# Kernel tuning notes

Hardware: AMD Instinct MI355X
Metric: run time of the kernel (lower is better)

Reference implementation:

```python
import numpy as np
import jax
import jax.numpy as jnp
from jax import lax

D_MODEL = 2048
BATCH = 1
SEQ = 8192
DEPTH = 1

HEAD_DIM = 128
N_HEADS = D_MODEL // HEAD_DIM
N_HEADS_DIL = (3 * N_HEADS) // 8
N_HEADS_NSA = N_HEADS - N_HEADS_DIL
NSA_KV_GROUPS = 2
NSA_GROUP = N_HEADS_NSA // NSA_KV_GROUPS
N_NSA_BRANCHES = 3
DIL_PAIRS = ((128, 1), (512, 4), (2048, 16))
CMP_BLOCK = 32
CMP_STRIDE = 16
CMP_HIDDEN = 256
SEL_BLOCK = 64
N_SELECT = 16
NSA_WINDOW = 512
D_FF = 5632
ROPE_THETA = 10000.0
QBLK = 128
LN_EPS = 1e-5
NEG = -1e30
FORCE_BONUS = 1e4

D_DIL = N_HEADS_DIL * HEAD_DIM
D_NSA = N_HEADS_NSA * HEAD_DIM
KV_W = NSA_KV_GROUPS * HEAD_DIM
IN_COLS = 3 * D_DIL + D_NSA + 6 * KV_W + N_HEADS_NSA * N_NSA_BRANCHES


def layer_norm(x, g, b):
    xf = x.astype(jnp.float32)
    mu = xf.mean(-1, keepdims=True)
    var = jnp.square(xf - mu).mean(-1, keepdims=True)
    y = (xf - mu) * lax.rsqrt(var + LN_EPS) * g.astype(jnp.float32) + b.astype(jnp.float32)
    return y.astype(x.dtype)


def swiglu(x, w1, w3, w2):
    return (jax.nn.silu(x @ w1) * (x @ w3)) @ w2


def rope_tables(pos_f):
    inv_freq = ROPE_THETA ** (-jnp.arange(0, HEAD_DIM, 2, dtype=jnp.float32) / HEAD_DIM)
    ang = pos_f.astype(jnp.float32)[..., None] * inv_freq
    return jnp.cos(ang), jnp.sin(ang)


def apply_rope(x, cos, sin):
    xf = x.astype(jnp.float32)
    x1, x2 = jnp.split(xf, 2, axis=-1)
    c, s = cos[:, :, None, :], sin[:, :, None, :]
    return jnp.concatenate([x1 * c - x2 * s, x2 * c + x1 * s], axis=-1).astype(x.dtype)


def masked_softmax(s, mask):
    s = jnp.where(mask, s.astype(jnp.float32), NEG)
    m = s.max(-1, keepdims=True)
    e = jnp.where(mask, jnp.exp(s - m), 0.0)
    return e / jnp.maximum(e.sum(-1, keepdims=True), 1e-30)


def banded_causal_attention(q, k, v, window):
    N, H, L, D = q.shape
    n_prev = -(-window // QBLK)
    nb = -(-L // QBLK)
    Lp = nb * QBLK
    qb = jnp.pad(q, ((0, 0), (0, 0), (0, Lp - L), (0, 0))).reshape(N, H, nb, QBLK, D)
    pad_kv = ((0, 0), (0, 0), (n_prev * QBLK, Lp - L), (0, 0))
    kb = jnp.pad(k, pad_kv).reshape(N, H, nb + n_prev, QBLK, D)
    vb = jnp.pad(v, pad_kv).reshape(N, H, nb + n_prev, QBLK, D)
    kband = jnp.concatenate([kb[:, :, j:j + nb] for j in range(n_prev + 1)], axis=3)
    vband = jnp.concatenate([vb[:, :, j:j + nb] for j in range(n_prev + 1)], axis=3)
    s = jnp.einsum('nhbqd,nhbkd->nhbqk', qb, kband).astype(jnp.float32) * (D ** -0.5)
    qpos = jnp.arange(nb)[:, None] * QBLK + jnp.arange(QBLK)[None, :]
    kpos = jnp.arange(nb)[:, None] * QBLK - n_prev * QBLK + jnp.arange((n_prev + 1) * QBLK)[None, :]
    dist = qpos[:, :, None] - kpos[:, None, :]
    mask = (dist >= 0) & (dist <= window) & (kpos[:, None, :] >= 0)
    s = jnp.where(mask, s, NEG)
    m = s.max(-1, keepdims=True)
    e = jnp.exp(s - m)
    l = e.sum(-1)
    o = jnp.einsum('nhbqk,nhbkd->nhbqd', e, vband) / l[..., None]
    lse = m[..., 0] + jnp.log(l)
    return o.reshape(N, H, Lp, D)[:, :, :L], lse.reshape(N, H, Lp)[:, :, :L]


def dilated_attention(q, k, v):
    B, S, H, D = q.shape
    outs, lses = [], []
    for window, dil in DIL_PAIRS:
        L = S // dil

        def to_sub(t):
            return t.reshape(B, L, dil, H, D).transpose(0, 2, 3, 1, 4).reshape(B * dil, H, L, D)

        o, lse = banded_causal_attention(to_sub(q), to_sub(k), to_sub(v), window // dil)
        outs.append(o.reshape(B, dil, H, L, D).transpose(0, 3, 1, 2, 4).reshape(B, S, H, D))
        lses.append(lse.reshape(B, dil, H, L).transpose(0, 3, 1, 2).reshape(B, S, H))
    w = jax.nn.softmax(jnp.stack(lses, 0), axis=0)
    return (w[..., None] * jnp.stack(outs, 0)).sum(0).astype(q.dtype)


def native_sparse_attention(q, kc_tok, vc_tok, ks, vs, kw, vw, gates, positions,
                            cmp_pe, cmp_w1, cmp_b1, cmp_w2, cmp_b2):
    B, S, HN, D = q.shape
    G, HG = NSA_KV_GROUPS, NSA_GROUP
    scale = D ** -0.5
    n_cmp = (S - CMP_BLOCK) // CMP_STRIDE + 1
    n_sel = S // SEL_BLOCK
    k_sel = min(N_SELECT, n_sel)
    nb = S // QBLK

    cidx = np.arange(n_cmp)[:, None] * CMP_STRIDE + np.arange(CMP_BLOCK)[None, :]

    def compress(tok, j):
        blk = tok[:, cidx] + cmp_pe[j][None, None, :, None, :]
        flat = blk.transpose(0, 1, 3, 2, 4).reshape(B, n_cmp, G, CMP_BLOCK * D)
        hdn = jax.nn.gelu(flat @ cmp_w1[j] + cmp_b1[j])
        return hdn @ cmp_w2[j] + cmp_b2[j]

    pos_c = (positions[:, cidx[:, 0]] + positions[:, cidx[:, -1]]).astype(jnp.float32) * 0.5
    cos_c, sin_c = rope_tables(pos_c)
    kc = apply_rope(compress(kc_tok, 0), cos_c, sin_c).transpose(0, 2, 1, 3)
    vc = compress(vc_tok, 1).transpose(0, 2, 1, 3)
    cmp_end = jnp.asarray(cidx[:, -1])

    c_lo, c_hi = cidx[:, 0][:, None], cidx[:, -1][:, None]
    s_lo = (np.arange(n_sel) * SEL_BLOCK)[None, :]
    overlap = jnp.asarray(((c_lo <= s_lo + SEL_BLOCK - 1) & (c_hi >= s_lo)).astype(np.float32))
    sel_start = jnp.arange(n_sel) * SEL_BLOCK

    ks_blocks = ks.transpose(0, 2, 1, 3).reshape(B, G, n_sel, SEL_BLOCK, D)
    vs_blocks = vs.transpose(0, 2, 1, 3).reshape(B, G, n_sel, SEL_BLOCK, D)
    pad_w = ((0, 0), (0, 0), (NSA_WINDOW, 0), (0, 0))
    kw_pad = jnp.pad(kw.transpose(0, 2, 1, 3), pad_w)
    vw_pad = jnp.pad(vw.transpose(0, 2, 1, 3), pad_w)
    qg = q.reshape(B, S, G, HG, D).transpose(0, 2, 3, 1, 4)
    gg = gates.reshape(B, S, G, HG, N_NSA_BRANCHES).transpose(0, 2, 3, 1, 4)
    gather_blocks = jax.vmap(jax.vmap(lambda kb, ix: kb[ix]))

    def block_fn(i):
        t0 = i * QBLK
        t = t0 + jnp.arange(QBLK)
        qb = lax.dynamic_slice_in_dim(qg, t0, QBLK, axis=3)
        gb = lax.dynamic_slice_in_dim(gg, t0, QBLK, axis=3)
        s = jnp.einsum('bghqd,bgnd->bghqn', qb, kc) * scale
        p_cmp = masked_softmax(s, cmp_end[None, :] <= t[:, None])
        o_cmp = jnp.einsum('bghqn,bgnd->bghqd', p_cmp, vc)
        imp = p_cmp.sum(2) @ overlap
        valid = sel_start[None, :] <= t[:, None]
        cur = t // SEL_BLOCK
        jj = jnp.arange(n_sel)[None, :]
        forced = (jj == 0) | (jj == cur[:, None]) | (jj == cur[:, None] - 1)
        score = jnp.where(valid, imp + jnp.where(forced, FORCE_BONUS, 0.0), NEG)
        _, sel = lax.top_k(score, k_sel)
        sel_valid = jnp.take_along_axis(jnp.broadcast_to(valid, score.shape), sel, axis=-1)
        ks_g = gather_blocks(ks_blocks, sel).reshape(B, G, QBLK, k_sel * SEL_BLOCK, D)
        vs_g = gather_blocks(vs_blocks, sel).reshape(B, G, QBLK, k_sel * SEL_BLOCK, D)
        kpos = sel[..., None] * SEL_BLOCK + jnp.arange(SEL_BLOCK)
        smask = (sel_valid[..., None] & (kpos <= t[:, None, None])).reshape(B, G, QBLK, k_sel * SEL_BLOCK)
        s = jnp.einsum('bghqd,bgqkd->bghqk', qb, ks_g) * scale
        p = masked_softmax(s, smask[:, :, None])
        o_slc = jnp.einsum('bghqk,bgqkd->bghqd', p, vs_g)
        kwb = lax.dynamic_slice_in_dim(kw_pad, t0, QBLK + NSA_WINDOW, axis=2)
        vwb = lax.dynamic_slice_in_dim(vw_pad, t0, QBLK + NSA_WINDOW, axis=2)
        kpos_w = t0 - NSA_WINDOW + jnp.arange(QBLK + NSA_WINDOW)
        dist = t[:, None] - kpos_w[None, :]
        wmask = (dist >= 0) & (dist < NSA_WINDOW) & (kpos_w[None, :] >= 0)
        s = jnp.einsum('bghqd,bgkd->bghqk', qb, kwb) * scale
        p = masked_softmax(s, wmask)
        o_win = jnp.einsum('bghqk,bgkd->bghqd', p, vwb)
        return gb[..., 0:1] * o_cmp + gb[..., 1:2] * o_slc + gb[..., 2:3] * o_win

    out = lax.map(block_fn, jnp.arange(nb))
    return out.transpose(1, 0, 4, 2, 3, 5).reshape(B, S, HN, D).astype(q.dtype)


def split_in_proj(proj):
    sizes = (D_DIL, D_DIL, D_DIL, D_NSA, KV_W, KV_W, KV_W, KV_W, KV_W, KV_W,
             N_HEADS_NSA * N_NSA_BRANCHES)
    offs = [int(o) for o in np.cumsum(sizes)[:-1]]
    return jnp.split(proj, offs, axis=-1)


def hybrid_mixer(h, cos, sin, positions, w_in, gate_b, cmp_pe, cmp_w1, cmp_b1, cmp_w2, cmp_b2, w_out):
    B, S, _ = h.shape
    proj = h @ w_in
    qa, ka, va, qn, kc, vc, ks, vs, kw, vw, g = split_in_proj(proj)

    def heads(t, n):
        return t.reshape(B, S, n, HEAD_DIM)

    out_a = dilated_attention(apply_rope(heads(qa, N_HEADS_DIL), cos, sin),
                              apply_rope(heads(ka, N_HEADS_DIL), cos, sin),
                              heads(va, N_HEADS_DIL))
    gates = jax.nn.sigmoid((g + gate_b).astype(jnp.float32)).reshape(B, S, N_HEADS_NSA, N_NSA_BRANCHES)
    out_b = native_sparse_attention(
        apply_rope(heads(qn, N_HEADS_NSA), cos, sin),
        heads(kc, NSA_KV_GROUPS), heads(vc, NSA_KV_GROUPS),
        apply_rope(heads(ks, NSA_KV_GROUPS), cos, sin), heads(vs, NSA_KV_GROUPS),
        apply_rope(heads(kw, NSA_KV_GROUPS), cos, sin), heads(vw, NSA_KV_GROUPS),
        gates, positions, cmp_pe, cmp_w1, cmp_b1, cmp_w2, cmp_b2)
    mixed = jnp.concatenate([out_a, out_b.astype(out_a.dtype)], axis=2).reshape(B, S, D_MODEL)
    return (mixed @ w_out).astype(h.dtype)


def setup_inputs(seed: int = 0) -> dict:
    key = jax.random.key(seed)
    ks = jax.random.split(key, 24)
    beta = (8.0 * DEPTH) ** -0.25
    nrm = jax.random.normal
    f32 = jnp.float32
    return {
        "x": nrm(ks[0], (BATCH, SEQ, D_MODEL), f32),
        "positions": jnp.broadcast_to(jnp.arange(SEQ, dtype=jnp.int32), (BATCH, SEQ)),
        "ln1_g": 1.0 + 0.02 * nrm(ks[1], (DEPTH, D_MODEL), f32),
        "ln1_b": 0.02 * nrm(ks[2], (DEPTH, D_MODEL), f32),
        "ffn1_w1": nrm(ks[3], (DEPTH, D_MODEL, D_FF), f32) * D_MODEL ** -0.5,
        "ffn1_w3": nrm(ks[4], (DEPTH, D_MODEL, D_FF), f32) * D_MODEL ** -0.5,
        "ffn1_w2": nrm(ks[5], (DEPTH, D_FF, D_MODEL), f32) * D_FF ** -0.5 * beta,
        "w_in": nrm(ks[6], (DEPTH, D_MODEL, IN_COLS), f32) * D_MODEL ** -0.5,
        "gate_b": 0.1 * nrm(ks[7], (DEPTH, N_HEADS_NSA * N_NSA_BRANCHES), f32),
        "cmp_pe": 0.1 * nrm(ks[8], (DEPTH, 2, CMP_BLOCK, HEAD_DIM), f32),
        "cmp_w1": nrm(ks[9], (DEPTH, 2, CMP_BLOCK * HEAD_DIM, CMP_HIDDEN), f32) * (CMP_BLOCK * HEAD_DIM) ** -0.5,
        "cmp_b1": 0.02 * nrm(ks[10], (DEPTH, 2, CMP_HIDDEN), f32),
# ... rest of the reference not shown
```

## Files before the change

### kernel.hip

```cpp
#include <hip/hip_runtime.h>
#include <hip/hip_cooperative_groups.h>
#include <cstdio>
#include <cstdint>
namespace cg = cooperative_groups;

#ifndef PROBE_REP_MASK
#define PROBE_REP_MASK 0
#endif
#ifndef N_LAUNCH_PER_PHASE
#define N_LAUNCH_PER_PHASE 0
#endif

#define LAS __attribute__((address_space(3)))
typedef unsigned short bf16_t;
typedef short bf16x8 __attribute__((ext_vector_type(8)));
typedef float f32x4 __attribute__((ext_vector_type(4)));
typedef float f32x2 __attribute__((ext_vector_type(2)));
typedef unsigned u32x4 __attribute__((ext_vector_type(4)));
typedef unsigned u32x2 __attribute__((ext_vector_type(2)));

constexpr int S = 8192, DM = 2048, DFF = 5632, HD = 128;
constexpr int NH_DIL = 6, NH_NSA = 10, NG = 2, HG = 5;
constexpr int D_DIL = 768, D_NSA = 1280;
constexpr int IN_COLS = 5150, IN_PAD = 5376;
// ... 539 lines not shown
            l = wave_sum(l);
            float os0 = 0.f, os1 = 0.f;
#pragma unroll
            for (int r = 0; r < 16; ++r) { const int j = __builtin_amdgcn_readfirstlane(sel[r]); if (j >= 0) { int cnt = t - 64 * j + 1; cnt = cnt > 64 ? 64 : cnt;
                for (int kk = 0; kk < cnt; ++kk) { const float pk = __uint_as_float(__builtin_amdgcn_readlane(__float_as_uint(ss[r]), kk));
                    const unsigned v = *(const unsigned*)(VS + ((size_t)g * S + 64 * j + kk) * 128 + 2 * lane); os0 += pk * bflo(v); os1 += pk * bfhi(v); } } }
            const float invs = 1.f / l;
            float sw[8]; float mw = -INFINITY;
#pragma unroll
            for (int it = 0; it < 8; ++it) { const int kp = t - 511 + lane + 64 * it; float v = -INFINITY; if (kp >= 0) v = dot128(qs, KW + ((size_t)g * S + kp) * 128); sw[it] = v; mw = fmaxf(mw, v); }
            mw = wave_max(mw);
            float lw = 0.f;
#pragma unroll
            for (int it = 0; it < 8; ++it) { const float e = fast_exp2(sw[it] - mw); sw[it] = e; lw += e; }
            lw = wave_sum(lw);
            float ow0 = 0.f, ow1 = 0.f;
#pragma unroll
            for (int it = 0; it < 8; ++it) { const int kp0 = t - 511 + 64 * it; int k0 = kp0 < 0 ? -kp0 : 0; k0 = k0 > 64 ? 64 : k0;
                for (int kk = k0; kk < 64; ++kk) { const float pk = __uint_as_float(__builtin_amdgcn_readlane(__float_as_uint(sw[it]), kk));
                    const unsigned v = *(const unsigned*)(VW + ((size_t)g * S + kp0 + kk) * 128 + 2 * lane); ow0 += pk * bflo(v); ow1 += pk * bfhi(v); } }
            const float invw = 1.f / lw;
            const float g0 = GT[(size_t)t * 32 + h * 3 + 0], g1 = GT[(size_t)t * 32 + h * 3 + 1], g2 = GT[(size_t)t * 32 + h * 3 + 2];
            const float r0 = g0 * oc0 + g1 * os0 * invs + g2 * ow0 * invw, r1 = g0 * oc1 + g1 * os1 * invs + g2 * ow1 * invw;
            *(unsigned*)(MX + (size_t)t * DM + D_DIL + h * 128 + 2 * lane) = pk2(r0, r1);
        }
        __syncthreads();
    }
}

namespace att {
typedef short s16x4 __attribute__((ext_vector_type(4)));
constexpr int KP = 272, VP = 288;
constexpr int KT_BYTES = 64 * KP, VT_BYTES = 64 * VP;
constexpr int L_K0 = 0, L_K1 = KT_BYTES, L_V0 = 2 * KT_BYTES, L_V1 = 2 * KT_BYTES + VT_BYTES;
constexpr int L_MISC = 73728;
constexpr int L_SLOT = 143360;
constexpr unsigned W_CAUSAL = 0x80000000u;
constexpr size_t OV_OD = 0, OV_LSE = 40 * MiB, OV_OC = 41 * MiB, OV_SEL = 82 * MiB;

struct TileSrc { const char* K; const char* V; size_t kst, vst; };

__device__ __forceinline__ void tile_load(u32x4 (&r)[4], const TileSrc& s, int key0, int tid) {
    const int k = tid >> 4, cc = (tid & 15) * 16;
    const char* kp = s.K + (size_t)(key0 + k) * s.kst + cc; const char* vp = s.V + (size_t)(key0 + k) * s.vst + cc;
    r[0] = *(const u32x4*)kp; r[1] = *(const u32x4*)(kp + 32 * s.kst); r[2] = *(const u32x4*)vp; r[3] = *(const u32x4*)(vp + 32 * s.vst);
}
__device__ __forceinline__ void tile_store(LAS unsigned char* lds, int buf, const u32x4 (&r)[4], int tid) {
    const int k = tid >> 4, cc = (tid & 15) * 16;
    const int lam = 16 * ((k >> 2) & 1) + 4 * ((k >> 3) & 3) + (k & 3);
    const int lv = (k & 16) + 8 * ((k >> 2) & 1) + 4 * ((k >> 3) & 1) + (k & 3);
    LAS unsigned char* Kt = lds + (buf ? L_K1 : L_K0); LAS unsigned char* Vt = lds + (buf ? L_V1 : L_V0);
    *(LAS u32x4*)(Kt + lam * KP + cc) = r[0]; *(LAS u32x4*)(Kt + (lam + 32) * KP + cc) = r[1];
    *(LAS u32x4*)(Vt + lv * VP + cc) = r[2]; *(LAS u32x4*)(Vt + (lv + 32) * VP + cc) = r[3];
}
struct QState { bf16x8 qf[4]; f32x4 o[8]; float m, l; };
__device__ __forceinline__ void q_reset(QState& st) {
#pragma unroll
    for (int i = 0; i < 8; ++i) st.o[i] = (f32x4){0.f, 0.f, 0.f, 0.f};
    st.m = -1e30f; st.l = 0.f;
}
__device__ __forceinline__ void q_load(QState& st, const bf16_t* qrow, int g) {
#pragma unroll
    for (int ds = 0; ds < 4; ++ds) st.qf[ds] = *(const bf16x8*)(qrow + 32 * ds + 8 * g);
    q_reset(st);
}
__device__ __forceinline__ void qk_tile(f32x4 (&s)[4], const LAS unsigned char* Kt, const QState& st, int c, int g) {
    const LAS unsigned char* kb = Kt + c * KP + g * 16;
#pragma unroll
    for (int T = 0; T < 4; ++T) { s[T] = (f32x4){0.f, 0.f, 0.f, 0.f};
#pragma unroll
        for (int ds = 0; ds < 4; ++ds) { const bf16x8 kf = *(const LAS bf16x8*)(kb + T * 16 * KP + ds * 64); s[T] = __builtin_amdgcn_mfma_f32_16x16x32_bf16(kf, st.qf[ds], s[T], 0, 0, 0); } }
}
__device__ __forceinline__ void mask_tile(f32x4 (&s)[4], int dq, unsigned W, bool en, int g) {
#pragma unroll
    for (int T = 0; T < 4; ++T)
#pragma unroll
        for (int r = 0; r < 4; ++r) { const int kt = 32 * (T >> 1) + 8 * g + 4 * (T & 1) + r; if (!(en && (unsigned)(dq - kt) < W)) s[T][r] = -INFINITY; }
}
__device__ __forceinline__ float group_max(float v) { v = fmaxf(v, __shfl_xor(v, 16)); v = fmaxf(v, __shfl_xor(v, 32)); return v; }
__device__ __forceinline__ float group_sum(float v) { v += __shfl_xor(v, 16); v += __shfl_xor(v, 32); return v; }
template <bool PV> __device__ __forceinline__ void softmax_online(f32x4 (&s)[4], QState& st) {
    float mx = -INFINITY;
#pragma unroll
    for (int T = 0; T < 4; ++T)
#pragma unroll
        for (int r = 0; r < 4; ++r) mx = fmaxf(mx, s[T][r]);
    mx = group_max(mx);
    const float mn = fmaxf(st.m, mx), alpha = fast_exp2(st.m - mn); st.m = mn;
    float sum = 0.f;
#pragma unroll
    for (int T = 0; T < 4; ++T)
#pragma unroll
        for (int r = 0; r < 4; ++r) { const float e = fast_exp2(s[T][r] - mn); s[T][r] = e; sum += e; }
    st.l = st.l * alpha + sum;
    if (PV) {
#pragma unroll
        for (int i = 0; i < 8; ++i) st.o[i] = st.o[i] * alpha;
    }
}
__device__ __forceinline__ s16x4 tr_read(const LAS unsigned char* p) { return __builtin_bit_cast(s16x4, __builtin_amdgcn_ds_read_tr16_b64_v4i16((LAS s16x4*)p)); }
__device__ __forceinline__ void pv_tile(const f32x4 (&s)[4], const LAS unsigned char* Vt, QState& st, int c, int g) {
    const LAS unsigned char* vb = Vt + (16 * (g >> 1) + 4 * (g & 1) + (c >> 2)) * VP + (c & 3) * 8;
#pragma unroll
    for (int ch = 0; ch < 2; ++ch) {
        u32x4 pw; pw.x = pg8::cvt_pk_bf16(s[2 * ch][0], s[2 * ch][1]); pw.y = pg8::cvt_pk_bf16(s[2 * ch][2], s[2 * ch][3]);
        pw.z = pg8::cvt_pk_bf16(s[2 * ch + 1][0], s[2 * ch + 1][1]); pw.w = pg8::cvt_pk_bf16(s[2 * ch + 1][2], s[2 * ch + 1][3]);
        const bf16x8 pf = __builtin_bit_cast(bf16x8, pw);
#pragma unroll
        for (int dt = 0; dt < 8; ++dt) {
            const s16x4 lo = tr_read(vb + ch * 32 * VP + dt * 32), hi = tr_read(vb + ch * 32 * VP + 8 * VP + dt * 32);
            const bf16x8 vf = (bf16x8){lo[0], lo[1], lo[2], lo[3], hi[0], hi[1], hi[2], hi[3]};
            st.o[dt] = __builtin_amdgcn_mfma_f32_16x16x32_bf16(vf, pf, st.o[dt], 0, 0, 0);
        }
    }
}
template <bool PV, class F>
__device__ __forceinline__ void attn_pass(LAS unsigned char* lds, const TileSrc& src, int t0, int t1, QState& st, const F& f, int tid, int c, int g) {
    if (t0 >= t1) return;
    u32x4 r[4];
    tile_load(r, src, 64 * t0, tid); tile_store(lds, 0, r, tid); __syncthreads();
    for (int t = t0; t < t1; ++t) {
        const int buf = (t - t0) & 1;
        if (t + 1 < t1) tile_load(r, src, 64 * (t + 1), tid);
        if (f.relevant(t)) {
            f32x4 s[4]; qk_tile(s, lds + (buf ? L_K1 : L_K0), st, c, g); mask_tile(s, f.dq(t), f.W(), f.en(t), g); softmax_online<PV>(s, st);
            if (PV) pv_tile(s, lds + (buf ? L_V1 : L_V0), st, c, g);
        }
        if (t + 1 < t1) tile_store(lds, buf ^ 1, r, tid);
        __syncthreads();
    }
}
__device__ __forceinline__ int next_unit(unsigned* ctr, LAS unsigned char* lds) {
    LAS int* slot = (LAS int*)(lds + L_SLOT);
    __syncthreads();
    if (threadIdx.x == 0) *slot = (int)atomicAdd(ctr, 1u);
    __syncthreads();
    return *slot;
}

struct DilF { int iq, iw;
    __device__ __forceinline__ bool relevant(int t) const { return 64 * t <= iw + 15 && 64 * t + 63 >= iw - 128; }
    __device__ __forceinline__ int dq(int t) const { return iq - 64 * t; }
    __device__ __forceinline__ unsigned W() const { return 129u; }
    __device__ __forceinline__ bool en(int) const { return true; } };
__device__ __forceinline__ void dil_unit(const Params& p, LAS unsigned char* lds, int u) {
    const int tid = threadIdx.x, lane = tid & 63, wave = __builtin_amdgcn_readfirstlane(tid >> 6), c = lane & 15, g = lane >> 4;
    const int cfg = u / 384, v = u % 384, h = v % NH_DIL, rb = v / NH_DIL;
    const int dil = cfg == 0 ? 1 : (cfg == 1 ? 4 : 16), nb = (S / dil) / 128, r = rb / nb, b = rb % nb;
    unsigned char* ws = p.ws;
    const int iw = 128 * b + 16 * wave, iq = iw + c, tok = dil * iq + r;
    QState st; q_load(st, (const bf16_t*)(ws + OFF_QA) + (size_t)tok * D_DIL + h * 128, g);
    TileSrc src{(const char*)(ws + OFF_KA) + ((size_t)r * D_DIL + h * 128) * 2, (const char*)(ws + OFF_VA) + ((size_t)r * D_DIL + h * 128) * 2, (size_t)dil * D_DIL * 2, (size_t)dil * D_DIL * 2};
    DilF f{iq, iw};
    attn_pass<true>(lds, src, b == 0 ? 0 : 2 * (b - 1), 2 * b + 2, st, f, tid, c, g);
    const float lt = group_sum(st.l), inv = 1.f / lt;
    bf16_t* od = (bf16_t*)(ws + OFF_HID + OV_OD) + ((size_t)cfg * S + tok) * D_DIL + h * 128 + 4 * g;
#pragma unroll
    for (int dt = 0; dt < 8; ++dt) { u32x2 w; w.x = pg8::cvt_pk_bf16(st.o[dt][0] * inv, st.o[dt][1] * inv); w.y = pg8::cvt_pk_bf16(st.o[dt][2] * inv, st.o[dt][3] * inv); *(u32x2*)(od + 16 * dt) = w; }
    if (g == 0) ((float*)(ws + OFF_HID + OV_LSE))[((size_t)cfg * S + tok) * 8 + h] = st.m + __log2f(lt);
}
__device__ __forceinline__ void dil_merge(const Params& p) {
    unsigned char* ws = p.ws;
    const bf16_t* OD = (const bf16_t*)(ws + OFF_HID + OV_OD); const float* LSE = (const float*)(ws + OFF_HID + OV_LSE); bf16_t* MX = (bf16_t*)(ws + OFF_XB);
    const int gt = blockIdx.x * NTHREADS + threadIdx.x, GT_ = gridDim.x * NTHREADS;
    for (int i = gt; i < S * NH_DIL * 16; i += GT_) {
        const int ch = i & 15, th = i >> 4, h = th % NH_DIL, t = th / NH_DIL;
        const float l0 = LSE[((size_t)0 * S + t) * 8 + h], l1 = LSE[((size_t)1 * S + t) * 8 + h], l2 = LSE[((size_t)2 * S + t) * 8 + h];
        const float mx = fmaxf(l0, fmaxf(l1, l2)); float w0 = fast_exp2(l0 - mx), w1 = fast_exp2(l1 - mx), w2 = fast_exp2(l2 - mx);
        const float inv = 1.f / (w0 + w1 + w2); w0 *= inv; w1 *= inv; w2 *= inv;
        const size_t off = (size_t)t * D_DIL + h * 128 + 8 * ch;
        const u32x4 a = *(const u32x4*)(OD + off), b = *(const u32x4*)(OD + (size_t)S * D_DIL + off), cc = *(const u32x4*)(OD + (size_t)2 * S * D_DIL + off);
        u32x4 o;
#pragma unroll
        for (int e = 0; e < 4; ++e) o[e] = pk2(w0 * bflo(a[e]) + w1 * bflo(b[e]) + w2 * bflo(cc[e]), w0 * bfhi(a[e]) + w1 * bfhi(b[e]) + w2 * bfhi(cc[e]));
// ... 26 lines not shown
            const bf16x8 bfr = *(const LAS bf16x8*)(Ach + c * AP + (32 * ks + 8 * g4) * 2);
#pragma unroll
            for (int nn = 0; nn < 2; ++nn) { const bf16x8 afr = *(const bf16x8*)(W1T + (size_t)(32 * wave + 16 * nn + c) * 4096 + 512 * kc + 32 * ks + 8 * g4);
                acc[nn] = __builtin_amdgcn_mfma_f32_16x16x32_bf16(afr, bfr, acc[nn], 0, 0, 0); }
        }
        __syncthreads();
    }
#pragma unroll
    for (int nn = 0; nn < 2; ++nn) { const int hb = 32 * wave + 16 * nn + 4 * g4; const f32x4 bb = *(const f32x4*)(p.cb1 + j * 256 + hb);
        u32x2 w; w.x = pk2(gelu_tanh(acc[nn][0] + bb[0]), gelu_tanh(acc[nn][1] + bb[1])); w.y = pk2(gelu_tanh(acc[nn][2] + bb[2]), gelu_tanh(acc[nn][3] + bb[3]));
        *(LAS u32x2*)(HDl + c * HP + hb * 2) = w; }
    __syncthreads();
    { f32x4 a2 = (f32x4){0.f, 0.f, 0.f, 0.f};
#pragma unroll
      for (int ks = 0; ks < 8; ++ks) { const bf16x8 afr = *(const bf16x8*)(W2T + (size_t)(16 * wave + c) * 256 + 32 * ks + 8 * g4); const bf16x8 bfr = *(const LAS bf16x8*)(HDl + c * HP + (32 * ks + 8 * g4) * 2);
          a2 = __builtin_amdgcn_mfma_f32_16x16x32_bf16(afr, bfr, a2, 0, 0, 0); }
      const int d = 16 * wave + 4 * g4; const f32x4 bb = *(const f32x4*)(p.cb2 + j * 128 + d);
      *(LAS f32x4*)(OUTF + c * OP + d) = a2 + bb; }
    __syncthreads();
    if (j == 0) {
        bf16_t* KC = (bf16_t*)(ws + OFF_KC) + ((size_t)grp * 512 + n0) * 128;
#pragma unroll
        for (int e = 0; e < 2; ++e) { const int idx = tid + 512 * e, n = idx >> 6, d = idx & 63;
            if (n0 + n >= NCMP) { KC[n * 128 + d] = 0; KC[n * 128 + d + 64] = 0; }
            else { const int nn = n0 + n; const double pc = 0.5 * ((double)p.pos[16 * nn] + (double)p.pos[16 * nn + 31]); float cs, sn; rope_cs(pc, d, cs, sn);
                const float x1 = OUTF[n * OP + d], x2 = OUTF[n * OP + d + 64]; KC[n * 128 + d] = (bf16_t)f2bf(x1 * cs - x2 * sn); KC[n * 128 + d + 64] = (bf16_t)f2bf(x2 * cs + x1 * sn); } }
    } else {
        bf16_t* VC = (bf16_t*)(ws + OFF_VC) + ((size_t)grp * 512 + n0) * 128;
#pragma unroll
        for (int e = 0; e < 4; ++e) { const int idx = tid + 512 * e, n = idx >> 7, d = idx & 127; VC[n * 128 + d] = (n0 + n >= NCMP) ? (bf16_t)0 : (bf16_t)f2bf(OUTF[n * OP + d]); }
    }
}

struct CmpF { int dq0; bool act;
    __device__ __forceinline__ bool relevant(int) const { return act; }
    __device__ __forceinline__ int dq(int t) const { return dq0 - 64 * t; }
    __device__ __forceinline__ unsigned W() const { return W_CAUSAL; }
    __device__ __forceinline__ bool en(int) const { return true; } };
__device__ __forceinline__ void cmp_unit(const Params& p, LAS unsigned char* lds, int u) {
    const int tid = threadIdx.x, lane = tid & 63, wave = __builtin_amdgcn_readfirstlane(tid >> 6), c = lane & 15, g = lane >> 4;
    const int qb = 511 - (u >> 1), grp = u & 1;
    unsigned char* ws = p.ws;
    constexpr int PP = 513;
    LAS float* Psum = (LAS float*)(lds + L_MISC);
    const int tw = 16 * qb, tq = tw + c;
    const bool act = wave < HG;
    const int h = HG * grp + (act ? wave : 0);
    for (int i = tid; i < 16 * PP; i += NTHREADS) Psum[i] = 0.f;
    __syncthreads();
    const int ncq = tq >= 31 ? (tq - 31) / 16 + 1 : 0;
    const int ncw = (tw + 15 >= 31) ? (tw + 15 - 31) / 16 + 1 : 0;
    const int nt = (ncw + 63) >> 6;
    QState st; q_load(st, (const bf16_t*)(ws + OFF_QN) + (size_t)tq * D_NSA + h * 128, g);
    TileSrc src{(const char*)(ws + OFF_KC) + (size_t)grp * 512 * 256, (const char*)(ws + OFF_VC) + (size_t)grp * 512 * 256, 256, 256};
    CmpF f{ncq - 1, act};
    attn_pass<false>(lds, src, 0, nt, st, f, tid, c, g);
    const float mfin = st.m, lt = group_sum(st.l), invl = lt > 0.f ? 1.f / lt : 0.f;
    if (nt > 0) {
        u32x4 r[4];
        tile_load(r, src, 0, tid); tile_store(lds, 0, r, tid); __syncthreads();
        for (int t = 0; t < nt; ++t) {
            const int buf = t & 1;
            if (t + 1 < nt) tile_load(r, src, 64 * (t + 1), tid);
            if (act) {
                f32x4 s[4]; qk_tile(s, lds + (buf ? L_K1 : L_K0), st, c, g); mask_tile(s, f.dq(t), W_CAUSAL, true, g);
#pragma unroll
                for (int T = 0; T < 4; ++T)
#pragma unroll
                    for (int rr = 0; rr < 4; ++rr) { const float e = fast_exp2(s[T][rr] - mfin) * invl; s[T][rr] = e;
                        const int kt = 32 * (T >> 1) + 8 * g + 4 * (T & 1) + rr;
                        __hip_atomic_fetch_add(Psum + c * PP + 64 * t + kt, e, __ATOMIC_RELAXED, __HIP_MEMORY_SCOPE_WORKGROUP); }
                pv_tile(s, lds + (buf ? L_V1 : L_V0), st, c, g);
            }
            if (t + 1 < nt) tile_store(lds, buf ^ 1, r, tid);
            __syncthreads();
        }
    }
    if (act) { const float g0 = ((const float*)(ws + OFF_GT))[(size_t)tq * 32 + h * 3 + 0];
        float* oc = (float*)(ws + OFF_HID + OV_OC) + (size_t)tq * D_NSA + h * 128 + 4 * g;
#pragma unroll
        for (int dt = 0; dt < 8; ++dt) *(f32x4*)(oc + 16 * dt) = st.o[dt] * g0; }
    for (int qi = 0; qi < 2; ++qi) {
        const int q = 2 * wave + qi, t = tw + q, cur = t >> 6;
        const LAS float* P = Psum + q * PP;
        float sc0, sc1;
        { const int jj = lane; float imp = 0.f;
#pragma unroll
          for (int n = 4 * jj - 1; n <= 4 * jj + 3; ++n) if (n >= 0 && n < NCMP) imp += P[n];
          const bool forced = (jj == 0) || (jj == cur) || (jj == cur - 1);
          sc0 = (jj <= cur) ? imp + (forced ? 1e4f : 0.f) : -1e30f; }
        { const int jj = lane + 64; float imp = 0.f;
#pragma unroll
          for (int n = 4 * jj - 1; n <= 4 * jj + 3; ++n) if (n >= 0 && n < NCMP) imp += P[n];
          const bool forced = (jj == cur) || (jj == cur - 1);
          sc1 = (jj <= cur) ? imp + (forced ? 1e4f : 0.f) : -1e30f; }
        unsigned long long mlo = 0ull, mhi = 0ull;
        for (int r = 0; r < 16; ++r) {
            const float mx = wave_max(fmaxf(sc0, sc1));
            if (!(mx > -1e29f)) break;
            const unsigned long long b0 = __ballot(sc0 == mx);
            if (b0) { const int idx = __builtin_ctzll(b0); mlo |= 1ull << idx; if (lane == idx) sc0 = -INFINITY; }
            else { const unsigned long long b1 = __ballot(sc1 == mx); const int idx = __builtin_ctzll(b1); mhi |= 1ull << idx; if (lane == idx) sc1 = -INFINITY; }
        }
        if (lane == 0) { u32x4 w; w.x = (unsigned)mlo; w.y = (unsigned)(mlo >> 32); w.z = (unsigned)mhi; w.w = (unsigned)(mhi >> 32);
            *(u32x4*)((unsigned*)(ws + OFF_HID + OV_SEL) + ((size_t)t * 2 + grp) * 4) = w; }
    }
}

struct WinF { int tq, tw;
    __device__ __forceinline__ bool relevant(int t) const { return 64 * t <= tw + 15 && 64 * t + 63 >= tw - 511; }
    __device__ __forceinline__ int dq(int t) const { return tq - 64 * t; }
    __device__ __forceinline__ unsigned W() const { return 512u; }
    __device__ __forceinline__ bool en(int) const { return true; } };
struct SlcF { int tq, tw; const LAS unsigned* selrow;
    __device__ __forceinline__ bool en(int t) const { return (selrow[t >> 5] >> (t & 31)) & 1u; }
    __device__ __forceinline__ bool relevant(int t) const { return 64 * t <= tw + 15 && __ballot(en(t)) != 0ull; }
    __device__ __forceinline__ int dq(int t) const { return tq - 64 * t; }
    __device__ __forceinline__ unsigned W() const { return W_CAUSAL; } };
__device__ __forceinline__ void slcwin_unit(const Params& p, LAS unsigned char* lds, int u) {
    const int tid = threadIdx.x, lane = tid & 63, wave = __builtin_amdgcn_readfirstlane(tid >> 6), c = lane & 15, g = lane >> 4;
    const int qb = 63 - u / NH_NSA, h = u % NH_NSA, grp = h / HG;
    unsigned char* ws = p.ws;
    const int tw = 128 * qb + 16 * wave, tq = tw + c;
    const float* GT = (const float*)(ws + OFF_GT) + (size_t)tq * 32 + h * 3;
    QState st; q_load(st, (const bf16_t*)(ws + OFF_QN) + (size_t)tq * D_NSA + h * 128, g);
    LAS unsigned* sel_lds = (LAS unsigned*)(lds + L_MISC);
    sel_lds[tid] = ((const unsigned*)(ws + OFF_HID + OV_SEL))[((size_t)(128 * qb + (tid >> 2)) * 2 + grp) * 4 + (tid & 3)];
    f32x4 res[8];
    { TileSrc src{(const char*)(ws + OFF_KW) + (size_t)grp * S * 256, (const char*)(ws + OFF_VW) + (size_t)grp * S * 256, 256, 256};
      WinF f{tq, tw};
      attn_pass<true>(lds, src, (2 * qb - 8) > 0 ? 2 * qb - 8 : 0, 2 * qb + 2, st, f, tid, c, g);
      const float sc = GT[2] / group_sum(st.l);
#pragma unroll
      for (int dt = 0; dt < 8; ++dt) res[dt] = st.o[dt] * sc; }
    q_reset(st);
    { TileSrc src{(const char*)(ws + OFF_KS) + (size_t)grp * S * 256, (const char*)(ws + OFF_VS) + (size_t)grp * S * 256, 256, 256};
      SlcF f{tq, tw, sel_lds + (16 * wave + c) * 4};
      attn_pass<true>(lds, src, 0, 2 * qb + 2, st, f, tid, c, g);
      const float sc = GT[1] / group_sum(st.l);
#pragma unroll
      for (int dt = 0; dt < 8; ++dt) res[dt] = res[dt] + st.o[dt] * sc; }
    const float* oc = (const float*)(ws + OFF_HID + OV_OC) + (size_t)tq * D_NSA + h * 128 + 4 * g;
    bf16_t* mx = (bf16_t*)(ws + OFF_XB) + (size_t)tq * DM + D_DIL + h * 128 + 4 * g;
#pragma unroll
    for (int dt = 0; dt < 8; ++dt) { const f32x4 o = res[dt] + *(const f32x4*)(oc + 16 * dt);
        u32x2 w; w.x = pg8::cvt_pk_bf16(o[0], o[1]); w.y = pg8::cvt_pk_bf16(o[2], o[3]); *(u32x2*)(mx + 16 * dt) = w; }
}
}


#ifndef NAIVE_COMPRESS
#define NAIVE_COMPRESS 0
#endif
#ifndef NAIVE_DIL
#define NAIVE_DIL 0
#endif
#ifndef NAIVE_NSA
#define NAIVE_NSA 0
#endif
__device__ __forceinline__ void phase_mix_a(const Params& p, LAS unsigned char* lds, int rep) {
#if NAIVE_COMPRESS
    compress_naive(p, lds);
#endif
#if NAIVE_DIL
    dilated_naive(p, lds);
#endif
#if !NAIVE_COMPRESS || !NAIVE_DIL
    unsigned* ctr = (unsigned*)(p.ws + OFF_CTL) + 0 + 4 * rep;
    constexpr int NC = NAIVE_COMPRESS ? 0 : 128, ND = NAIVE_DIL ? 0 : 1152;
    for (;;) { const int u = att::next_unit(ctr, lds); if (u >= NC + ND) break;
        if (u < NC) att::compress_unit(p, lds, u); else att::dil_unit(p, lds, u - NC); }
#endif
}
__device__ __forceinline__ void phase_mix_b(const Params& p, LAS unsigned char* lds, int rep) {
#if !NAIVE_NSA
    unsigned* ctr = (unsigned*)(p.ws + OFF_CTL) + 1 + 4 * rep;
    for (;;) { const int u = att::next_unit(ctr, lds); if (u >= 1024) break; att::cmp_unit(p, lds, u); }
#endif
#if !NAIVE_DIL
    att::dil_merge(p);
#endif
}
__device__ __forceinline__ void phase_mix_c(const Params& p, LAS unsigned char* lds, int rep) {
#if NAIVE_NSA
    nsa_naive(p, lds);
#else
    unsigned* ctr = (unsigned*)(p.ws + OFF_CTL) + 2 + 4 * rep;
    for (;;) { const int u = att::next_unit(ctr, lds); if (u >= 640) break; att::slcwin_unit(p, lds, u); }
#endif
}


#define XB_TMO      128
#define XB_XCNT(j)  (256  + 64 * (j))
#define XB_XSUB(j)  (1280 + 64 * (j))
#define XB_XGEN(j)  (2304 + 64 * (j))
#define XB_TOP      3328
#define XB_TOPGEN   3392
#define XCD_BAR_WORDS 3456
#define XB_SPIN_CAP (1u << 22)
constexpr int CW_BAR = 4096;
constexpr int L_BARST = 143376;
__device__ __forceinline__ unsigned xb_ld(unsigned* p)              { return __hip_atomic_load(p, __ATOMIC_RELAXED, __HIP_MEMORY_SCOPE_AGENT); }
__device__ __forceinline__ unsigned xb_add(unsigned* p, unsigned v) { return __hip_atomic_fetch_add(p, v, __ATOMIC_RELAXED, __HIP_MEMORY_SCOPE_AGENT); }
__device__ __forceinline__ unsigned xb_xcc_id() { return (unsigned)__builtin_amdgcn_s_getreg((3 << 11) | 20) & 0xFu; }
#define XB_SPIN(cond, bar) do { unsigned _sp = 0; while (cond) { __builtin_amdgcn_s_sleep(1); \
    if ((++_sp & 255u) == 0u) { if (xb_ld(&(bar)[XB_TMO])) break; if (_sp > XB_SPIN_CAP) { atomicAdd(&(bar)[XB_TMO], 1u); break; } } } } while (0)
struct XcdBarrier { unsigned* bar; unsigned x; volatile LAS unsigned* st; };
__device__ __forceinline__ XcdBarrier xcd_barrier_post(unsigned* bar, volatile LAS unsigned* st) {
    XcdBarrier b; b.bar = bar; b.x = xb_xcc_id(); b.st = st;
// ... 132 lines not shown
```

Before: 2.156 ms.

## Software-pipeline attention tiles, restructure compressed-attention units and top-k selection

The attention inner loop gains a triple-buffered V ring and issues the next tile's QK MFMA before the current tile's softmax and PV, which overlaps load, QK and PV. Masking is skipped for tiles that lie fully inside the window. Rescaling is skipped when the running max does not change, and the group reductions use permlane swaps instead of shuffles. The compressed-attention unit now handles 64 queries across all 8 waves with per-wave importance accumulators in place of LDS atomics. Its top-k selection switches to a radix bit search with a shortcut for early positions. The changes bring more LDS use, more register pressure and a risk of tie-order differences in selection.

```diff
diff --git a/kernel.hip b/kernel.hip
--- a/kernel.hip
+++ b/kernel.hip
@@ -595,8 +595,8 @@
 typedef short s16x4 __attribute__((ext_vector_type(4)));
 constexpr int KP = 272, VP = 288;
 constexpr int KT_BYTES = 64 * KP, VT_BYTES = 64 * VP;
-constexpr int L_K0 = 0, L_K1 = KT_BYTES, L_V0 = 2 * KT_BYTES, L_V1 = 2 * KT_BYTES + VT_BYTES;
-constexpr int L_MISC = 73728;
+constexpr int L_K0 = 0, L_K1 = KT_BYTES, L_V0 = 2 * KT_BYTES, L_V1 = 2 * KT_BYTES + VT_BYTES, L_V2 = 2 * KT_BYTES + 2 * VT_BYTES;
+constexpr int L_MISC = 90112;
 constexpr int L_SLOT = 143360;
 constexpr unsigned W_CAUSAL = 0x80000000u;
 constexpr size_t OV_OD = 0, OV_LSE = 40 * MiB, OV_OC = 41 * MiB, OV_SEL = 82 * MiB;
@@ -608,11 +608,13 @@
     const char* kp = s.K + (size_t)(key0 + k) * s.kst + cc; const char* vp = s.V + (size_t)(key0 + k) * s.vst + cc;
     r[0] = *(const u32x4*)kp; r[1] = *(const u32x4*)(kp + 32 * s.kst); r[2] = *(const u32x4*)vp; r[3] = *(const u32x4*)(vp + 32 * s.vst);
 }
-__device__ __forceinline__ void tile_store(LAS unsigned char* lds, int buf, const u32x4 (&r)[4], int tid) {
+__device__ __forceinline__ int k_off(int kb) { return kb ? L_K1 : L_K0; }
+__device__ __forceinline__ int v_off(int vb) { return vb == 0 ? L_V0 : (vb == 1 ? L_V1 : L_V2); }
+__device__ __forceinline__ void tile_store(LAS unsigned char* lds, int kb, int vb, const u32x4 (&r)[4], int tid) {
     const int k = tid >> 4, cc = (tid & 15) * 16;
     const int lam = 16 * ((k >> 2) & 1) + 4 * ((k >> 3) & 3) + (k & 3);
     const int lv = (k & 16) + 8 * ((k >> 2) & 1) + 4 * ((k >> 3) & 1) + (k & 3);
-    LAS unsigned char* Kt = lds + (buf ? L_K1 : L_K0); LAS unsigned char* Vt = lds + (buf ? L_V1 : L_V0);
+    LAS unsigned char* Kt = lds + k_off(kb); LAS unsigned char* Vt = lds + v_off(vb);
     *(LAS u32x4*)(Kt + lam * KP + cc) = r[0]; *(LAS u32x4*)(Kt + (lam + 32) * KP + cc) = r[1];
     *(LAS u32x4*)(Vt + lv * VP + cc) = r[2]; *(LAS u32x4*)(Vt + (lv + 32) * VP + cc) = r[3];
 }
@@ -634,32 +636,42 @@
 #pragma unroll
         for (int ds = 0; ds < 4; ++ds) { const bf16x8 kf = *(const LAS bf16x8*)(kb + T * 16 * KP + ds * 64); s[T] = __builtin_amdgcn_mfma_f32_16x16x32_bf16(kf, st.qf[ds], s[T], 0, 0, 0); } }
 }
-__device__ __forceinline__ void mask_tile(f32x4 (&s)[4], int dq, unsigned W, bool en, int g) {
+__device__ __forceinline__ void mask_tile(f32x4 (&s)[4], int dq, unsigned W, int g) {
 #pragma unroll
     for (int T = 0; T < 4; ++T)
 #pragma unroll
-        for (int r = 0; r < 4; ++r) { const int kt = 32 * (T >> 1) + 8 * g + 4 * (T & 1) + r; if (!(en && (unsigned)(dq - kt) < W)) s[T][r] = -INFINITY; }
-}
-__device__ __forceinline__ float group_max(float v) { v = fmaxf(v, __shfl_xor(v, 16)); v = fmaxf(v, __shfl_xor(v, 32)); return v; }
-__device__ __forceinline__ float group_sum(float v) { v += __shfl_xor(v, 16); v += __shfl_xor(v, 32); return v; }
-template <bool PV> __device__ __forceinline__ void softmax_online(f32x4 (&s)[4], QState& st) {
-    float mx = -INFINITY;
+        for (int r = 0; r < 4; ++r) { const int kt = 32 * (T >> 1) + 8 * g + 4 * (T & 1) + r; if (!((unsigned)(dq - kt) < W)) s[T][r] = -INFINITY; }
+}
+__device__ __forceinline__ float group_max(float x) {
+    auto s = __builtin_amdgcn_permlane16_swap(__float_as_uint(x), __float_as_uint(x), false, false); x = fmaxf(__uint_as_float(s[0]), __uint_as_float(s[1]));
+    auto t = __builtin_amdgcn_permlane32_swap(__float_as_uint(x), __float_as_uint(x), false, false); return fmaxf(__uint_as_float(t[0]), __uint_as_float(t[1]));
+}
+__device__ __forceinline__ float group_sum(float x) {
+    auto s = __builtin_amdgcn_permlane16_swap(__float_as_uint(x), __float_as_uint(x), false, false); x = __uint_as_float(s[0]) + __uint_as_float(s[1]);
+    auto t = __builtin_amdgcn_permlane32_swap(__float_as_uint(x), __float_as_uint(x), false, false); return __uint_as_float(t[0]) + __uint_as_float(t[1]);
+}
+template <bool PV, bool HAS_EN> __device__ __forceinline__ void softmax_online(f32x4 (&s)[4], QState& st, bool en) {
+    float mx = fmaxf(fmaxf(s[0][0], s[0][1]), fmaxf(s[0][2], s[0][3]));
+#pragma unroll
+    for (int T = 1; T < 4; ++T) mx = fmaxf(mx, fmaxf(fmaxf(s[T][0], s[T][1]), fmaxf(s[T][2], s[T][3])));
+    if (HAS_EN) mx = en ? mx : -INFINITY;
+    mx = group_max(mx);
+    const float mn = fmaxf(st.m, mx);
+    if (__ballot(mn > st.m) != 0ull) {
+        const float alpha = fast_exp2(st.m - mn); st.l *= alpha;
+        if (PV) {
+#pragma unroll
+            for (int i = 0; i < 8; ++i) st.o[i] = st.o[i] * alpha;
+        }
+    }
+    st.m = mn;
+    const float mnl = HAS_EN ? (en ? mn : INFINITY) : mn;
+    float sum = 0.f;
 #pragma unroll
     for (int T = 0; T < 4; ++T)
 #pragma unroll
-        for (int r = 0; r < 4; ++r) mx = fmaxf(mx, s[T][r]);
-    mx = group_max(mx);
-    const float mn = fmaxf(st.m, mx), alpha = fast_exp2(st.m - mn); st.m = mn;
-    float sum = 0.f;
-#pragma unroll
-    for (int T = 0; T < 4; ++T)
-#pragma unroll
-        for (int r = 0; r < 4; ++r) { const float e = fast_exp2(s[T][r] - mn); s[T][r] = e; sum += e; }
-    st.l = st.l * alpha + sum;
-    if (PV) {
-#pragma unroll
-        for (int i = 0; i < 8; ++i) st.o[i] = st.o[i] * alpha;
-    }
+        for (int r = 0; r < 4; ++r) { const float e = fast_exp2(s[T][r] - mnl); s[T][r] = e; sum += e; }
+    st.l += sum;
 }
 __device__ __forceinline__ s16x4 tr_read(const LAS unsigned char* p) { return __builtin_bit_cast(s16x4, __builtin_amdgcn_ds_read_tr16_b64_v4i16((LAS s16x4*)p)); }
 __device__ __forceinline__ void pv_tile(const f32x4 (&s)[4], const LAS unsigned char* Vt, QState& st, int c, int g) {
@@ -677,22 +689,40 @@
         }
     }
 }
+#define ATT_STEP(RST, RLD) do { \
+        if (t + 3 < t1) tile_load(RLD, src, 64 * (t + 3), tid); \
+        const int relmn = (t + 1 < t1) ? f.mode(t + 1) : 0; const bool reln = relmn != 0; \
+        if (reln) qk_tile(sn, lds + k_off(kb ^ 1), st, c, g); \
+        if (rel) { if (relm == 2) mask_tile(sc, f.dq(t), f.W(), g); softmax_online<PV, F::HAS_EN>(sc, st, f.en(t)); if (PV) pv_tile(sc, lds + v_off(vb), st, c, g); } \
+        const int vb2 = vb == 0 ? 2 : vb - 1; \
+        if (t + 2 < t1) tile_store(lds, kb, vb2, RST, tid); \
+        __syncthreads(); \
+        _Pragma("unroll") for (int T = 0; T < 4; ++T) sc[T] = sn[T]; \
+        rel = reln; relm = relmn; kb ^= 1; vb = vb == 2 ? 0 : vb + 1; ++t; } while (0)
 template <bool PV, class F>
 __device__ __forceinline__ void attn_pass(LAS unsigned char* lds, const TileSrc& src, int t0, int t1, QState& st, const F& f, int tid, int c, int g) {
     if (t0 >= t1) return;
-    u32x4 r[4];
-    tile_load(r, src, 64 * t0, tid); tile_store(lds, 0, r, tid); __syncthreads();
-    for (int t = t0; t < t1; ++t) {
-        const int buf = (t - t0) & 1;
-        if (t + 1 < t1) tile_load(r, src, 64 * (t + 1), tid);
-        if (f.relevant(t)) {
-            f32x4 s[4]; qk_tile(s, lds + (buf ? L_K1 : L_K0), st, c, g); mask_tile(s, f.dq(t), f.W(), f.en(t), g); softmax_online<PV>(s, st);
-            if (PV) pv_tile(s, lds + (buf ? L_V1 : L_V0), st, c, g);
-        }
-        if (t + 1 < t1) tile_store(lds, buf ^ 1, r, tid);
-        __syncthreads();
-    }
-}
+    u32x4 ra[4], rb[4];
+    tile_load(ra, src, 64 * t0, tid);
+    if (t0 + 1 < t1) tile_load(rb, src, 64 * (t0 + 1), tid);
+    tile_store(lds, 0, 0, ra, tid);
+    if (t0 + 2 < t1) tile_load(ra, src, 64 * (t0 + 2), tid);
+    if (t0 + 1 < t1) tile_store(lds, 1, 1, rb, tid);
+    __syncthreads();
+    f32x4 sc[4], sn[4];
+#pragma unroll
+    for (int T = 0; T < 4; ++T) { sc[T] = (f32x4){0.f, 0.f, 0.f, 0.f}; sn[T] = sc[T]; }
+    int relm = f.mode(t0); bool rel = relm != 0;
+    if (rel) qk_tile(sc, lds + L_K0, st, c, g);
+    __syncthreads();
+    int kb = 0, vb = 0, t = t0;
+    while (t < t1) {
+        ATT_STEP(ra, rb);
+        if (t >= t1) break;
+        ATT_STEP(rb, ra);
+    }
+}
+#undef ATT_STEP
 __device__ __forceinline__ int next_unit(unsigned* ctr, LAS unsigned char* lds) {
     LAS int* slot = (LAS int*)(lds + L_SLOT);
     __syncthreads();
@@ -701,8 +731,8 @@
     return *slot;
 }
 
-struct DilF { int iq, iw;
-    __device__ __forceinline__ bool relevant(int t) const { return 64 * t <= iw + 15 && 64 * t + 63 >= iw - 128; }
+struct DilF { int iq, iw; static constexpr bool HAS_EN = false;
+    __device__ __forceinline__ int mode(int t) const { if (!(64 * t <= iw + 15 && 64 * t + 63 >= iw - 128)) return 0; return (64 * t >= iw + 15 - 128 && 64 * t + 63 <= iw) ? 1 : 2; }
     __device__ __forceinline__ int dq(int t) const { return iq - 64 * t; }
     __device__ __forceinline__ unsigned W() const { return 129u; }
     __device__ __forceinline__ bool en(int) const { return true; } };
@@ -795,89 +825,97 @@
     }
 }
 
-struct CmpF { int dq0; bool act;
-    __device__ __forceinline__ bool relevant(int) const { return act; }
-    __device__ __forceinline__ int dq(int t) const { return dq0 - 64 * t; }
-    __device__ __forceinline__ unsigned W() const { return W_CAUSAL; }
-    __device__ __forceinline__ bool en(int) const { return true; } };
 __device__ __forceinline__ void cmp_unit(const Params& p, LAS unsigned char* lds, int u) {
     const int tid = threadIdx.x, lane = tid & 63, wave = __builtin_amdgcn_readfirstlane(tid >> 6), c = lane & 15, g = lane >> 4;
-    const int qb = 511 - (u >> 1), grp = u & 1;
+    const int qb = 127 - (u >> 1), grp = u & 1;
+    const int qg = wave & 3, hs = wave >> 2;
     unsigned char* ws = p.ws;
-    constexpr int PP = 513;
-    LAS float* Psum = (LAS float*)(lds + L_MISC);
-    const int tw = 16 * qb, tq = tw + c;
-    const bool act = wave < HG;
-    const int h = HG * grp + (act ? wave : 0);
-    for (int i = tid; i < 16 * PP; i += NTHREADS) Psum[i] = 0.f;
-    __syncthreads();
+    constexpr int IP = 130;
+    LAS float* IMP0 = (LAS float*)(lds + L_V1 + VT_BYTES);
+    LAS float* IMPW = IMP0 + wave * 16 * IP;
+    for (int i = lane; i < 16 * IP; i += 64) IMPW[i] = 0.f;
+    const int tw = 64 * qb + 16 * qg, tq = tw + c;
     const int ncq = tq >= 31 ? (tq - 31) / 16 + 1 : 0;
-    const int ncw = (tw + 15 >= 31) ? (tw + 15 - 31) / 16 + 1 : 0;
-    const int nt = (ncw + 63) >> 6;
-    QState st; q_load(st, (const bf16_t*)(ws + OFF_QN) + (size_t)tq * D_NSA + h * 128, g);
+    const int ncw0 = tw >= 31 ? (tw - 31) / 16 + 1 : 0;
+    const int ncb = (64 * qb + 63 - 31) / 16 + 1;
+    const int nt = (ncb + 63) >> 6;
     TileSrc src{(const char*)(ws + OFF_KC) + (size_t)grp * 512 * 256, (const char*)(ws + OFF_VC) + (size_t)grp * 512 * 256, 256, 256};
-    CmpF f{ncq - 1, act};
-    attn_pass<false>(lds, src, 0, nt, st, f, tid, c, g);
-    const float mfin = st.m, lt = group_sum(st.l), invl = lt > 0.f ? 1.f / lt : 0.f;
-    if (nt > 0) {
+    for (int hr = 0; hr < 3; ++hr) {
+        const bool act = (hs == 0) || (hr < 2);
+        const int h = HG * grp + (hs == 0 ? hr : (hr < 2 ? 3 + hr : 4));
+        QState st; q_load(st, (const bf16_t*)(ws + OFF_QN) + (size_t)tq * D_NSA + h * 128, g);
         u32x4 r[4];
-        tile_load(r, src, 0, tid); tile_store(lds, 0, r, tid); __syncthreads();
+        tile_load(r, src, 0, tid); tile_store(lds, 0, 0, r, tid); __syncthreads();
+        for (int t = 0; t < nt; ++t) {
+            const int buf = t & 1;
+            if (t + 1 < nt) tile_load(r, src, 64 * (t + 1), tid);
+            if (act) { f32x4 s[4]; qk_tile(s, lds + k_off(buf), st, c, g); if (64 * t + 63 > ncw0 - 1) mask_tile(s, ncq - 1 - 64 * t, W_CAUSAL, g); softmax_online<false, false>(s, st, true); }
+            if (t + 1 < nt) tile_store(lds, buf ^ 1, buf ^ 1, r, tid);
+            __syncthreads();
+        }
+        const float mfin = st.m, lt = group_sum(st.l), invl = lt > 0.f ? 1.f / lt : 0.f;
+        float carry = 0.f;
+        tile_load(r, src, 0, tid); tile_store(lds, 0, 0, r, tid); __syncthreads();
         for (int t = 0; t < nt; ++t) {
             const int buf = t & 1;
             if (t + 1 < nt) tile_load(r, src, 64 * (t + 1), tid);
             if (act) {
-                f32x4 s[4]; qk_tile(s, lds + (buf ? L_K1 : L_K0), st, c, g); mask_tile(s, f.dq(t), W_CAUSAL, true, g);
+                f32x4 s[4]; qk_tile(s, lds + k_off(buf), st, c, g); if (64 * t + 63 > ncw0 - 1) mask_tile(s, ncq - 1 - 64 * t, W_CAUSAL, g);
 #pragma unroll
                 for (int T = 0; T < 4; ++T)
 #pragma unroll
-                    for (int rr = 0; rr < 4; ++rr) { const float e = fast_exp2(s[T][rr] - mfin) * invl; s[T][rr] = e;
-                        const int kt = 32 * (T >> 1) + 8 * g + 4 * (T & 1) + rr;
-                        __hip_atomic_fetch_add(Psum + c * PP + 64 * t + kt, e, __ATOMIC_RELAXED, __HIP_MEMORY_SCOPE_WORKGROUP); }
-                pv_tile(s, lds + (buf ? L_V1 : L_V0), st, c, g);
+                    for (int rr = 0; rr < 4; ++rr) s[T][rr] = fast_exp2(s[T][rr] - mfin) * invl;
+                const float R0 = __shfl(s[1][3], (lane + 48) & 63), R1 = __shfl(s[3][3], (lane + 48) & 63);
+                const float lp0 = g > 0 ? R0 : carry, lp1 = g > 0 ? R1 : R0; carry = R1;
+                LAS float* ip = IMPW + c * IP + 16 * t + 2 * g;
+                f32x2 a = *(LAS f32x2*)ip, b = *(LAS f32x2*)(ip + 8);
+                a.x += (s[0][0] + s[0][1]) + (s[0][2] + s[0][3]) + lp0; a.y += (s[1][0] + s[1][1]) + (s[1][2] + s[1][3]) + s[0][3];
+                b.x += (s[2][0] + s[2][1]) + (s[2][2] + s[2][3]) + lp1; b.y += (s[3][0] + s[3][1]) + (s[3][2] + s[3][3]) + s[2][3];
+                *(LAS f32x2*)ip = a; *(LAS f32x2*)(ip + 8) = b;
+                pv_tile(s, lds + v_off(buf), st, c, g);
             }
-            if (t + 1 < nt) tile_store(lds, buf ^ 1, r, tid);
+            if (t + 1 < nt) tile_store(lds, buf ^ 1, buf ^ 1, r, tid);
             __syncthreads();
         }
-    }
-    if (act) { const float g0 = ((const float*)(ws + OFF_GT))[(size_t)tq * 32 + h * 3 + 0];
-        float* oc = (float*)(ws + OFF_HID + OV_OC) + (size_t)tq * D_NSA + h * 128 + 4 * g;
-#pragma unroll
-        for (int dt = 0; dt < 8; ++dt) *(f32x4*)(oc + 16 * dt) = st.o[dt] * g0; }
-    for (int qi = 0; qi < 2; ++qi) {
-        const int q = 2 * wave + qi, t = tw + q, cur = t >> 6;
-        const LAS float* P = Psum + q * PP;
-        float sc0, sc1;
-        { const int jj = lane; float imp = 0.f;
-#pragma unroll
-          for (int n = 4 * jj - 1; n <= 4 * jj + 3; ++n) if (n >= 0 && n < NCMP) imp += P[n];
-          const bool forced = (jj == 0) || (jj == cur) || (jj == cur - 1);
-          sc0 = (jj <= cur) ? imp + (forced ? 1e4f : 0.f) : -1e30f; }
-        { const int jj = lane + 64; float imp = 0.f;
-#pragma unroll
-          for (int n = 4 * jj - 1; n <= 4 * jj + 3; ++n) if (n >= 0 && n < NCMP) imp += P[n];
-          const bool forced = (jj == cur) || (jj == cur - 1);
-          sc1 = (jj <= cur) ? imp + (forced ? 1e4f : 0.f) : -1e30f; }
-        unsigned long long mlo = 0ull, mhi = 0ull;
-        for (int r = 0; r < 16; ++r) {
-            const float mx = wave_max(fmaxf(sc0, sc1));
-            if (!(mx > -1e29f)) break;
-            const unsigned long long b0 = __ballot(sc0 == mx);
-            if (b0) { const int idx = __builtin_ctzll(b0); mlo |= 1ull << idx; if (lane == idx) sc0 = -INFINITY; }
-            else { const unsigned long long b1 = __ballot(sc1 == mx); const int idx = __builtin_ctzll(b1); mhi |= 1ull << idx; if (lane == idx) sc1 = -INFINITY; }
+        if (act) { const float g0 = ((const float*)(ws + OFF_GT))[(size_t)tq * 32 + h * 3 + 0];
+            float* oc = (float*)(ws + OFF_HID + OV_OC) + (size_t)tq * D_NSA + h * 128 + 4 * g;
+#pragma unroll
+            for (int dt = 0; dt < 8; ++dt) *(f32x4*)(oc + 16 * dt) = st.o[dt] * g0; }
+    }
+    __syncthreads();
+    for (int i = 0; i < 8; ++i) {
+        const int qq = 8 * wave + i, t = 64 * qb + qq, cur = t >> 6;
+        const LAS float* A = IMP0 + ((qq >> 4) * 16 + (qq & 15)) * IP; const LAS float* B = A + 4 * 16 * IP;
+        const float i0 = A[lane] + B[lane], i1 = A[lane + 64] + B[lane + 64];
+        const float sc0 = (lane <= cur) ? i0 + (((lane == 0) || (lane == cur) || (lane == cur - 1)) ? 1e4f : 0.f) : -1e30f;
+        const float sc1 = (lane + 64 <= cur) ? i1 + (((lane + 64 == cur) || (lane + 64 == cur - 1)) ? 1e4f : 0.f) : -1e30f;
+        unsigned long long mlo, mhi;
+        if (cur < 16) { mlo = (2ull << cur) - 1ull; mhi = 0ull; }
+        else {
+            const unsigned u0 = __float_as_uint(sc0), u1 = __float_as_uint(sc1);
+            const unsigned k0 = (u0 & 0x80000000u) ? ~u0 : (u0 | 0x80000000u), k1 = (u1 & 0x80000000u) ? ~u1 : (u1 | 0x80000000u);
+            unsigned prefix = 0u;
+            for (int bit = 31; bit >= 0; --bit) { const unsigned cand = prefix | (1u << bit);
+                const int cnt = __popcll(__ballot(k0 >= cand)) + __popcll(__ballot(k1 >= cand)); if (cnt >= 16) prefix = cand; }
+            mlo = __ballot(k0 > prefix); mhi = __ballot(k1 > prefix);
+            unsigned long long e0 = __ballot(k0 == prefix), e1 = __ballot(k1 == prefix);
+            int need = 16 - __popcll(mlo) - __popcll(mhi);
+            while (need > 0 && e0) { const unsigned long long low = e0 & (~e0 + 1ull); mlo |= low; e0 ^= low; --need; }
+            while (need > 0 && e1) { const unsigned long long low = e1 & (~e1 + 1ull); mhi |= low; e1 ^= low; --need; }
         }
         if (lane == 0) { u32x4 w; w.x = (unsigned)mlo; w.y = (unsigned)(mlo >> 32); w.z = (unsigned)mhi; w.w = (unsigned)(mhi >> 32);
             *(u32x4*)((unsigned*)(ws + OFF_HID + OV_SEL) + ((size_t)t * 2 + grp) * 4) = w; }
     }
 }
 
-struct WinF { int tq, tw;
-    __device__ __forceinline__ bool relevant(int t) const { return 64 * t <= tw + 15 && 64 * t + 63 >= tw - 511; }
+struct WinF { int tq, tw; static constexpr bool HAS_EN = false;
+    __device__ __forceinline__ int mode(int t) const { if (!(64 * t <= tw + 15 && 64 * t + 63 >= tw - 511)) return 0; return (64 * t >= tw + 15 - 511 && 64 * t + 63 <= tw) ? 1 : 2; }
     __device__ __forceinline__ int dq(int t) const { return tq - 64 * t; }
     __device__ __forceinline__ unsigned W() const { return 512u; }
     __device__ __forceinline__ bool en(int) const { return true; } };
-struct SlcF { int tq, tw; const LAS unsigned* selrow;
+struct SlcF { int tq, tw; const LAS unsigned* selrow; static constexpr bool HAS_EN = true;
     __device__ __forceinline__ bool en(int t) const { return (selrow[t >> 5] >> (t & 31)) & 1u; }
-    __device__ __forceinline__ bool relevant(int t) const { return 64 * t <= tw + 15 && __ballot(en(t)) != 0ull; }
+    __device__ __forceinline__ int mode(int t) const { if (!(64 * t <= tw + 15 && __ballot(en(t)) != 0ull)) return 0; return (64 * t + 63 <= tw) ? 1 : 2; }
     __device__ __forceinline__ int dq(int t) const { return tq - 64 * t; }
     __device__ __forceinline__ unsigned W() const { return W_CAUSAL; } };
 __device__ __forceinline__ void slcwin_unit(const Params& p, LAS unsigned char* lds, int u) {
@@ -938,7 +976,7 @@
 __device__ __forceinline__ void phase_mix_b(const Params& p, LAS unsigned char* lds, int rep) {
 #if !NAIVE_NSA
     unsigned* ctr = (unsigned*)(p.ws + OFF_CTL) + 1 + 4 * rep;
-    for (;;) { const int u = att::next_unit(ctr, lds); if (u >= 1024) break; att::cmp_unit(p, lds, u); }
+    for (;;) { const int u = att::next_unit(ctr, lds); if (u >= 256) break; att::cmp_unit(p, lds, u); }
 #endif
 #if !NAIVE_DIL
     att::dil_merge(p);
```

Measured after the change: 1.962 ms. 1.1x faster.
